# Performance work log

Measured on AMD Instinct MI355X. Metric: run time of the kernel, lower is better.

The kernel has to match this reference:

```python
"""Hybrid bidirectional encoder layer (Hymba-style parallel head groups).

One combined input projection feeds two token mixers that read the same
RMS-normalised input: (A) a multi-scale centred pooling mixer (PoolFormer
style, 4 channel groups, windows 2/4/8/16) and (B) bidirectional differential
attention (Diff-Transformer style, QK-norm + rotary). Their outputs are
concatenated and mixed by one output projection. A gated MLP with a centred
width-3 depthwise convolution between the up-projection and the activation
is the channel mixer. The same weights serve two request batches.

Inputs:  x_prompt (BATCH, SEQ, D_MODEL), x_sample (DEC_BATCH, DEC_SEQ, D_MODEL)
Outputs: (y_prompt (BATCH, SEQ, D_MODEL), y_sample (DEC_BATCH, DEC_SEQ, D_MODEL))
"""
import math
import jax, jax.numpy as jnp
from jax import lax

D_MODEL = 1024
BATCH = 16
SEQ = 4096
DEPTH = 1
DEC_BATCH = 8
DEC_SEQ = 8192

N_HEADS = 4
HEAD_DIM = 64
V_DIM = 2 * HEAD_DIM
ATTN_WIDTH = N_HEADS * V_DIM
QK_WIDTH = N_HEADS * 2 * HEAD_DIM
POOL_WINDOWS = (2, 4, 8, 16)
N_POOL_GROUPS = len(POOL_WINDOWS)
POOL_GROUP_DIM = 128
POOL_WIDTH = N_POOL_GROUPS * POOL_GROUP_DIM
MIX_WIDTH = ATTN_WIDTH + POOL_WIDTH
IN_WIDTH = 2 * QK_WIDTH + ATTN_WIDTH + POOL_WIDTH
D_FF = 2816
CONV_WIDTH = 3
ROPE_THETA = 10000.0
Q_BLOCK = 128
EPS = 1e-6


def rms_norm(x, g):
    xf = x.astype(jnp.float32)
    y = xf * lax.rsqrt(jnp.mean(xf * xf, axis=-1, keepdims=True) + EPS)
    return (y * g.astype(jnp.float32)).astype(x.dtype)


def rope_tables(seq_len, dtype):
    inv = ROPE_THETA ** (-jnp.arange(0, HEAD_DIM, 2, dtype=jnp.float32) / HEAD_DIM)
    ang = jnp.arange(seq_len, dtype=jnp.float32)[:, None] * inv[None, :]
    ang = jnp.concatenate([ang, ang], axis=-1)
    return jnp.cos(ang).astype(dtype), jnp.sin(ang).astype(dtype)


def apply_rope(x, cos, sin):
    c = cos[None, :, None, None, :]
    s = sin[None, :, None, None, :]
    x1, x2 = jnp.split(x, 2, axis=-1)
    return x * c + jnp.concatenate([-x2, x1], axis=-1) * s


def diff_attention(q, k, v, lam):
    B, S = q.shape[0], q.shape[1]
    nb = S // Q_BLOCK
    scale = 1.0 / math.sqrt(HEAD_DIM)
    qb = jnp.moveaxis(q.reshape(B, nb, Q_BLOCK, N_HEADS, 2, HEAD_DIM), 1, 0)

    def one_block(qblk):
        s = jnp.einsum('bqhmd,bkhmd->bhmqk', qblk, k).astype(jnp.float32) * scale
        p = jax.nn.softmax(s, axis=-1)
        a = p[:, :, 0] - lam * p[:, :, 1]
        return jnp.einsum('bhqk,bkhe->bqhe', a.astype(v.dtype), v)

    o = lax.map(one_block, qb)
    return jnp.moveaxis(o, 0, 1).reshape(B, S, N_HEADS, V_DIM)


def multiscale_pool(p):
    B, S = p.shape[0], p.shape[1]
    pf = p.astype(jnp.float32)
    cs = jnp.concatenate([jnp.zeros((B, 1) + pf.shape[2:], jnp.float32),
                          jnp.cumsum(pf, axis=1)], axis=1)
    idx = jnp.arange(S)
    outs = []
    for g, w in enumerate(POOL_WINDOWS):
        lo = jnp.maximum(idx - w // 2, 0)
        hi = jnp.minimum(idx + w // 2 - 1, S - 1)
        csg = cs[:, :, g]
        tot = csg[:, hi + 1] - csg[:, lo]
        cnt = (hi - lo + 1).astype(jnp.float32)[None, :, None]
        outs.append(tot / cnt - pf[:, :, g])
    return jnp.stack(outs, axis=2).astype(p.dtype)


def depthwise_conv_centred(h, w, b):
    hp = jnp.pad(h, ((0, 0), (1, 1), (0, 0)))
    S = h.shape[1]
    return hp[:, 0:S] * w[0] + hp[:, 1:S + 1] * w[1] + hp[:, 2:S + 2] * w[2] + b


def encoder_layer(x, layer_idx, norm1_g, w_in, q_norm_g, k_norm_g, lambda_q1,
                  lambda_k1, lambda_q2, lambda_k2, subln_g, w_pool, pool_scale,
                  w_out, norm2_g, w_up, conv_w, conv_b, w_down):
    B, S, _ = x.shape
    lambda_init = 0.8 - 0.6 * math.exp(-0.3 * layer_idx)
    h = rms_norm(x, norm1_g)
    z = jnp.einsum('bsd,de->bse', h, w_in)
    zq, zk, zv, zp = jnp.split(
        z, [QK_WIDTH, 2 * QK_WIDTH, 2 * QK_WIDTH + ATTN_WIDTH], axis=-1)
    q = rms_norm(zq.reshape(B, S, N_HEADS, 2, HEAD_DIM), q_norm_g)
    k = rms_norm(zk.reshape(B, S, N_HEADS, 2, HEAD_DIM), k_norm_g)
    cos, sin = rope_tables(S, x.dtype)
    q = apply_rope(q, cos, sin)
    k = apply_rope(k, cos, sin)
    v = zv.reshape(B, S, N_HEADS, V_DIM)
    lam = (jnp.exp(jnp.sum(lambda_q1.astype(jnp.float32) * lambda_k1.astype(jnp.float32)))
           - jnp.exp(jnp.sum(lambda_q2.astype(jnp.float32) * lambda_k2.astype(jnp.float32)))
           + lambda_init)
    o = diff_attention(q, k, v, lam)
    o = rms_norm(o, subln_g) * (1.0 - lambda_init)
    o_attn = o.reshape(B, S, ATTN_WIDTH)
    pg = multiscale_pool(zp.reshape(B, S, N_POOL_GROUPS, POOL_GROUP_DIM))
    pg = jnp.einsum('bsgc,gce->bsge', pg, w_pool).reshape(B, S, POOL_WIDTH)
    o_pool = pg * pool_scale
    mixed = jnp.concatenate([o_attn, o_pool], axis=-1)
    x = x + jnp.einsum('bse,ed->bsd', mixed, w_out)
    h2 = rms_norm(x, norm2_g)
    u = jnp.einsum('bsd,df->bsf', h2, w_up)
    u = depthwise_conv_centred(u, conv_w, conv_b)
    gate, val = jnp.split(u, 2, axis=-1)
    x = x + jnp.einsum('bsf,fd->bsd', jax.nn.silu(gate) * val, w_down)
    return x


def setup_inputs(seed: int = 0) -> dict:
    key = jax.random.key(seed)
    ks = jax.random.split(key, 20)
    n = lambda k, shape, s: jax.random.normal(k, shape, jnp.float32) * s
    L = DEPTH
    return {
        "x_prompt": n(ks[0], (BATCH, SEQ, D_MODEL), 1.0),
        "x_sample": n(ks[1], (DEC_BATCH, DEC_SEQ, D_MODEL), 1.0),
        "norm1_g": 1.0 + n(ks[2], (L, D_MODEL), 0.02),
        "w_in": n(ks[3], (L, D_MODEL, IN_WIDTH), D_MODEL ** -0.5),
        "q_norm_g": 1.0 + n(ks[4], (L, HEAD_DIM), 0.02),
        "k_norm_g": 1.0 + n(ks[5], (L, HEAD_DIM), 0.02),
        "lambda_q1": n(ks[6], (L, HEAD_DIM), 0.1),
        "lambda_k1": n(ks[7], (L, HEAD_DIM), 0.1),
        "lambda_q2": n(ks[8], (L, HEAD_DIM), 0.1),
        "lambda_k2": n(ks[9], (L, HEAD_DIM), 0.1),
        "subln_g": 1.0 + n(ks[10], (L, V_DIM), 0.02),
        "w_pool": n(ks[11], (L, N_POOL_GROUPS, POOL_GROUP_DIM, POOL_GROUP_DIM), POOL_GROUP_DIM ** -0.5),
        "pool_scale": 1.0 + n(ks[12], (L, POOL_WIDTH), 0.1),
        "w_out": n(ks[13], (L, MIX_WIDTH, D_MODEL), MIX_WIDTH ** -0.5),
        "norm2_g": 1.0 + n(ks[14], (L, D_MODEL), 0.02),
        "w_up": n(ks[15], (L, D_MODEL, 2 * D_FF), D_MODEL ** -0.5),
        "conv_w": n(ks[16], (L, CONV_WIDTH, 2 * D_FF), CONV_WIDTH ** -0.5),
        "conv_b": n(ks[17], (L, 2 * D_FF), 0.01),
        "w_down": n(ks[18], (L, D_FF, D_MODEL), D_FF ** -0.5),
    }


def reference(x_prompt, x_sample, norm1_g, w_in, q_norm_g, k_norm_g, lambda_q1,
              lambda_k1, lambda_q2, lambda_k2, subln_g, w_pool, pool_scale,
              w_out, norm2_g, w_up, conv_w, conv_b, w_down):
    yp = x_prompt
    ys = x_sample
    for l in range(DEPTH):
        params = (norm1_g[l], w_in[l], q_norm_g[l], k_norm_g[l], lambda_q1[l],
                  lambda_k1[l], lambda_q2[l], lambda_k2[l], subln_g[l], w_pool[l],
                  pool_scale[l], w_out[l], norm2_g[l], w_up[l], conv_w[l],
                  conv_b[l], w_down[l])
        yp = encoder_layer(yp, l, *params)
        ys = encoder_layer(ys, l, *params)
    return (yp, ys)
```

## Files before the change

### kernel.hip

```cpp
#include <hip/hip_runtime.h>
#include <hip/hip_cooperative_groups.h>
#include <cstdio>
#include <cstdint>
namespace cg = cooperative_groups;

namespace pg8 {
#define PG8_LAS __attribute__((address_space(3)))
typedef unsigned short bf16_t;
typedef short bf16x8 __attribute__((ext_vector_type(8)));
typedef float f32x4 __attribute__((ext_vector_type(4)));
typedef unsigned u32x4 __attribute__((ext_vector_type(4)));
constexpr int BM = 256, BK = 64, HALF = 128, HTB = HALF * BK * 2  , STAGE_BYTES = 8 * HTB, NXCD = 8, WGM = 8;

__host__ __device__ __forceinline__ int lds_byte(int r, int c) { const int st = (r >> 4) * 2 + (c >> 5), rr = r & 15, cc = c & 31, ob = rr * 64 + cc * 2; return st * 1024 + (ob ^ (((ob >> 9) & 1) << 5)); }
__host__ __device__ __forceinline__ void stage_rc(int b, int& R, int& C) { const int st = b / 1024, sb = b % 1024, swz = sb ^ (((sb >> 9) & 1) << 5); R = (st >> 1) * 16 + swz / 64; C = (st & 1) * 32 + (swz % 64) / 2; }
__host__ __device__ __forceinline__ int perm32(int rho) { const int n = rho >> 4, i = rho & 15; return 8 * (i >> 2) + 4 * n + (i & 3); }

struct Unit { int pm, pn; };
struct Gemm { const bf16_t* A; const bf16_t* Bt; int M, N, K; };

struct StaticOrder {
    int nM, nN, nwg, G, c; int halo;
    __host__ __device__ void init_tiles(int nM_, int nN_, int G_, int c_, int halo_) { nM = nM_; nN = nN_; nwg = nM * nN; G = G_; c = c_; halo = halo_; }
    __device__ __forceinline__ long a_off(int pm, int K) const { return halo ? ((long)254 * pm - 1) * (long)K * 2 : (long)pm * 256 * (long)K * 2; }
    __host__ __device__ void init(int M, int N, int G_, int c_) { nM = M / BM; nN = N / BM; nwg = nM * nN; G = G_; c = c_; halo = 0; }
    __host__ __device__ bool next(int i, Unit& u) const {
        const long L = (long)i * G + c; if (L >= nwg) return false;
        int wgid = (int)L; { const int q = nwg / NXCD, r = nwg % NXCD, xcd = wgid % NXCD, off = wgid / NXCD; wgid = (xcd < r ? xcd * (q + 1) : r * (q + 1) + (xcd - r) * q) + off; }
        const int nig = WGM * nN, gid = wgid / nig, fm = gid * WGM, gsz = (nM - fm) < WGM ? (nM - fm) : WGM;
        u.pm = fm + ((wgid % nig) % gsz); u.pn = (wgid % nig) / gsz; return true;
    }
    __device__ __forceinline__ void a_ready(const Unit&) const {}
    __device__ __forceinline__ void done(const Unit&) const {}
};
__device__ __forceinline__ unsigned cvt_pk_bf16(float lo, float hi) { unsigned r; asm volatile("v_cvt_pk_bf16_f32 %0, %1, %2" : "=v"(r) : "v"(lo), "v"(hi)); return r; }
typedef float f32x2 __attribute__((ext_vector_type(2)));
typedef float f32x2 __attribute__((ext_vector_type(2)));
template <class Epi, class Sched, bool ALIGN_EPI = false, bool SP2 = false>
__device__ __forceinline__ void gemm_phase(PG8_LAS unsigned char* lds, const Gemm g, const Sched& S, const Epi& E) {
    int tid_ = threadIdx.x; asm volatile("" : "+v"(tid_));
    const int tid = tid_, wid = __builtin_amdgcn_readfirstlane(tid >> 6), lane = tid & 63, wr = wid >> 2, wc = wid & 3, fr = lane & 15, fq = lane >> 4;
    const int K = g.K, nt = K / BK;
    unsigned voffA[2], voffB[2];
#pragma unroll
    for (int i = 0; i < 2; ++i) { int R, C; stage_rc(tid * 16 + i * 8192, R, C); const int Rb = Epi::PERM ? ((R & ~31) + perm32(R & 31)) : R;
        voffA[i] = (unsigned)(R * K + C) * 2u; voffB[i] = (unsigned)(Rb * K + C) * 2u; }
    const size_t kstep = (size_t)(BK * 2);
    const size_t hstep = (size_t)HALF * K * 2;
    const size_t tstep = 2 * hstep;
    const unsigned ldsw = (unsigned)wid * 1024u;
    const int aoff = lds_byte(wr * 64 + fr, fq * 8), boff = lds_byte(wc * 32 + fr, fq * 8);
#define PG8_SA(b, h) (((b) * 2 + (h)) * HTB)
#define PG8_SB(b, h) ((4 + (b) * 2 + (h)) * HTB)
#define PG8_STAGE(bufoff, gbase, voff) do { _Pragma("unroll") for (int _i = 0; _i < 2; ++_i) \
        __builtin_amdgcn_global_load_lds((const unsigned*)((const char*)(gbase) + (voff)[_i]), (PG8_LAS unsigned*)(lds + (bufoff) + ldsw + _i * 8192), 16, 0, 0); } while (0)
#define PG8_LDA(dst, b, h) do { _Pragma("unroll") for (int m = 0; m < 4; ++m) _Pragma("unroll") for (int k = 0; k < 2; ++k) dst[m][k] = *(const PG8_LAS bf16x8*)(lds + PG8_SA(b, h) + aoff + m * 2048 + k * 1024); } while (0)
#define PG8_LDB(dst, b, h) do { _Pragma("unroll") for (int n = 0; n < 2; ++n) _Pragma("unroll") for (int k = 0; k < 2; ++k) dst[n][k] = *(const PG8_LAS bf16x8*)(lds + PG8_SB(b, h) + boff + n * 2048 + k * 1024); } while (0)
#define PG8_MMA(ai, bj, At, Bt) do { __builtin_amdgcn_s_setprio(1); _Pragma("unroll") for (int m = 0; m < 4; ++m) _Pragma("unroll") for (int n = 0; n < 2; ++n) _Pragma("unroll") for (int k = 0; k < 2; ++k) \
        acc[ai][bj][m][n] = __builtin_amdgcn_mfma_f32_16x16x32_bf16(Bt[n][k], At[m][k], acc[ai][bj][m][n], 0, 0, 0); __builtin_amdgcn_s_setprio(0); } while (0)
#define PG8_WAIT_V(n) asm volatile("s_waitcnt vmcnt(" #n ")" ::: "memory")
#define PG8_WAIT_L(n) asm volatile("s_waitcnt lgkmcnt(" #n ")" ::: "memory")
#define PG8_BAR __builtin_amdgcn_s_barrier()
#define PG8_SCHED __builtin_amdgcn_sched_barrier(0)
    Unit cur, nxt; int ui = 0;
    if (!S.next(0, cur)) return;
    f32x4 acc[2][2][4][2];
#pragma unroll
    for (int a = 0; a < 2; ++a)
#pragma unroll
        for (int b = 0; b < 2; ++b)
#pragma unroll
            for (int m = 0; m < 4; ++m)
#pragma unroll
                for (int n = 0; n < 2; ++n) acc[a][b][m][n] = (f32x4){0.f, 0.f, 0.f, 0.f};
    bf16x8 At[4][2], B0[2][2], B1[2][2];
    const char* cA = (const char*)g.A + S.a_off(cur.pm, K); const char* cB = (const char*)g.Bt + (size_t)cur.pn * tstep;
    S.a_ready(cur);
    if constexpr (SP2) {
        PG8_STAGE(PG8_SB(0, 0), cB, voffB); PG8_STAGE(PG8_SB(0, 1), cB + hstep, voffB); PG8_STAGE(PG8_SA(0, 0), cA, voffA); PG8_STAGE(PG8_SA(0, 1), cA + hstep, voffA);
        if (wr == 1) PG8_BAR;
        PG8_WAIT_V(2); PG8_BAR;
        PG8_STAGE(PG8_SB(1, 0), cB + kstep, voffB); PG8_STAGE(PG8_SA(1, 0), cA + kstep, voffA); PG8_STAGE(PG8_SB(1, 1), cB + hstep + kstep, voffB);
        PG8_WAIT_V(6); PG8_BAR;
    } else {
        PG8_STAGE(PG8_SB(0, 0), cB, voffB); PG8_STAGE(PG8_SA(0, 0), cA, voffA); PG8_STAGE(PG8_SB(0, 1), cB + hstep, voffB); PG8_STAGE(PG8_SA(0, 1), cA + hstep, voffA);
        if (wr == 1) PG8_BAR;
        PG8_WAIT_V(4); PG8_BAR;
        PG8_STAGE(PG8_SB(1, 0), cB + kstep, voffB); PG8_STAGE(PG8_SA(1, 0), cA + kstep, voffA); PG8_STAGE(PG8_SB(1, 1), cB + hstep + kstep, voffB);
        PG8_WAIT_V(6); PG8_BAR;
    }
    for (;;) {
        const bool has_next = S.next(ui + 1, nxt);
        const char* nA = has_next ? (const char*)g.A + S.a_off(nxt.pm, K) : cA; const char* nB = has_next ? (const char*)g.Bt + (size_t)nxt.pn * tstep : cB;
// ... 32 lines not shown
            }
        }
        if constexpr (ALIGN_EPI) { if (wr == 0) PG8_BAR; }
        if constexpr (!Epi::AFTER_DRAIN) { E(acc, cur, wr, wc, fr, fq); S.done(cur); }
        if (!has_next) break;
#pragma unroll
        for (int a = 0; a < 2; ++a)
#pragma unroll
            for (int b = 0; b < 2; ++b)
#pragma unroll
                for (int m = 0; m < 4; ++m)
#pragma unroll
                    for (int n = 0; n < 2; ++n) acc[a][b][m][n] = (f32x4){0.f, 0.f, 0.f, 0.f};
        cur = nxt; cA = nA; cB = nB; ++ui;
        if constexpr (ALIGN_EPI) { if (wr == 1) PG8_BAR; }
    }
    PG8_WAIT_V(0);
    if constexpr (!ALIGN_EPI) { if (wr == 0) PG8_BAR; }
    PG8_BAR;
    if constexpr (Epi::AFTER_DRAIN) { E.fused(acc, cur, wr, wc, fr, fq, lds, wid, lane); S.done(cur); }
#undef PG8_SA
#undef PG8_SB
#undef PG8_STAGE
#undef PG8_LDA
#undef PG8_LDB
#undef PG8_MMA
#undef PG8_WAIT_V
#undef PG8_WAIT_L
#undef PG8_BAR
#undef PG8_SCHED
}
}

using pg8::bf16_t; using pg8::bf16x8; using pg8::f32x4; using pg8::u32x4; using pg8::Unit; using pg8::cvt_pk_bf16;
#define LAS __attribute__((address_space(3)))
typedef float f32x16 __attribute__((ext_vector_type(16)));
typedef unsigned u32x2 __attribute__((ext_vector_type(2)));
constexpr int DM = 1024, MTOK = 131072, NPROMPT = 65536, SEQP = 4096, SEQS = 8192, DFF = 2816;
constexpr float EPSV = 1e-6f;
constexpr float QSCALE = 0.125f * 1.4426950408889634f;
constexpr size_t MiB = 1024 * 1024;
constexpr size_t WS_WQKP = 0, WS_WV = 3 * MiB, WS_WOUT = 4 * MiB, WS_WUP = 6 * MiB, WS_WDN = 17 * MiB, WS_COS = 23 * MiB, WS_SIN = 24 * MiB, WS_RSS = 25 * MiB, WS_QKG = 25 * MiB + 768 * 1024,
                 WS_XB = 26 * MiB, WS_Q = WS_XB, WS_K = WS_XB + 128 * MiB, WS_ACT = 282 * MiB, WS_VT = WS_ACT, WS_ZP = WS_ACT + 128 * MiB, WS_H = WS_ACT + 256 * MiB,
                 WS_END = WS_ACT + 704 * MiB;
constexpr int LDS_STAGE = 131072, LDS_EDGE = 8192, LDS_TOTAL = 147456;

struct Params {
    const float* in[19];
    float* out;
    unsigned char* ws;
};
enum { I_XP = 0, I_XS, I_N1G, I_WIN, I_QG, I_KG, I_LQ1, I_LK1, I_LQ2, I_LK2, I_SUBG, I_WPOOL, I_PSCALE, I_WOUT, I_N2G, I_WUP, I_CONVW, I_CONVB, I_WDOWN };

__device__ __forceinline__ bf16_t f2bf(float x) { unsigned u = __float_as_uint(x); u += 0x7fffu + ((u >> 16) & 1u); return (bf16_t)(u >> 16); }
__device__ __forceinline__ float bf2f(unsigned short b) { return __uint_as_float(((unsigned)b) << 16); }
__device__ __forceinline__ float bflo(unsigned w) { return __uint_as_float(w << 16); }
__device__ __forceinline__ float bfhi(unsigned w) { return __uint_as_float(w & 0xffff0000u); }
__device__ __forceinline__ u32x4 pack8(f32x4 a, f32x4 b) { u32x4 w; w.x = cvt_pk_bf16(a[0], a[1]); w.y = cvt_pk_bf16(a[2], a[3]); w.z = cvt_pk_bf16(b[0], b[1]); w.w = cvt_pk_bf16(b[2], b[3]); return w; }
__device__ __forceinline__ u32x2 pack4(f32x4 a) { u32x2 w; w.x = cvt_pk_bf16(a[0], a[1]); w.y = cvt_pk_bf16(a[2], a[3]); return w; }

struct EpiQKP {
    static constexpr bool PERM = true, AFTER_DRAIN = false;
    unsigned char* ws; const float *qkg  , *cosT, *sinT;
    __device__ __forceinline__ void operator()(f32x4 (&acc)[2][2][4][2], const Unit& u, int wr, int wc, int fr, int fq) const {
        const int kind = u.pn >> 1;
        bf16_t* base = (bf16_t*)(ws + (kind == 0 ? WS_Q : (kind == 1 ? WS_K : WS_ZP)));
        const int colbase = (u.pn & 1) * 256 + wc * 64, i0 = 8 * fq;
        if (kind < 2) {
            const float* g = qkg + kind * 64;
            const float osc = kind == 0 ? QSCALE : 1.0f;
            const f32x4 g00 = *(const f32x4*)(g + i0), g01 = *(const f32x4*)(g + i0 + 4), g10 = *(const f32x4*)(g + 32 + i0), g11 = *(const f32x4*)(g + 32 + i0 + 4);
#pragma unroll
            for (int ai = 0; ai < 2; ++ai)
#pragma unroll
                for (int m = 0; m < 4; ++m) {
                    const int row = u.pm * 256 + ai * 128 + wr * 64 + m * 16 + fr;
                    const int pos = row < NPROMPT ? (row & (SEQP - 1)) : (row & (SEQS - 1));
                    const f32x4 a00 = acc[ai][0][m][0], a01 = acc[ai][0][m][1], a10 = acc[ai][1][m][0], a11 = acc[ai][1][m][1];
                    f32x4 sq = a00 * a00 + a01 * a01 + a10 * a10 + a11 * a11;
                    float ss = (sq[0] + sq[1]) + (sq[2] + sq[3]);
                    ss += __shfl_xor(ss, 16); ss += __shfl_xor(ss, 32);
                    const float rstd = rsqrtf(ss * (1.0f / 64.0f) + EPSV) * osc;
                    const f32x4 cs0 = *(const f32x4*)(cosT + pos * 32 + i0), sn0 = *(const f32x4*)(sinT + pos * 32 + i0);
                    const f32x4 cs1 = *(const f32x4*)(cosT + pos * 32 + i0 + 4), sn1 = *(const f32x4*)(sinT + pos * 32 + i0 + 4);
                    const f32x4 y00 = a00 * rstd * g00, y01 = a01 * rstd * g01, y10 = a10 * rstd * g10, y11 = a11 * rstd * g11;
                    bf16_t* rp = base + (size_t)row * 512 + colbase + i0;
                    *(u32x4*)(rp) = pack8(y00 * cs0 - y10 * sn0, y01 * cs1 - y11 * sn1);
                    *(u32x4*)(rp + 32) = pack8(y10 * cs0 + y00 * sn0, y11 * cs1 + y01 * sn1);
                    asm volatile("" ::: "memory");
                }
        } else {
#pragma unroll
            for (int ai = 0; ai < 2; ++ai)
#pragma unroll
                for (int m = 0; m < 4; ++m) {
                    const int row = u.pm * 256 + ai * 128 + wr * 64 + m * 16 + fr;
                    bf16_t* rp = base + (size_t)row * 512 + colbase + i0;
#pragma unroll
                    for (int bj = 0; bj < 2; ++bj) *(u32x4*)(rp + 32 * bj) = pack8(acc[ai][bj][m][0], acc[ai][bj][m][1]);
                }
        }
    }
};
struct EpiVT {
    static constexpr bool PERM = true, AFTER_DRAIN = false;
    bf16_t* vT;
// ... 94 lines not shown
                for (int bj = 0; bj < 2; ++bj)
#pragma unroll
                    for (int n = 0; n < 2; ++n) *(LAS f32x4*)(edge + (blk * 2 + 1) * 256 + 128 * bj + pcol + 4 * n) = acc[ai][bj][3][n];
            }
        }
        asm volatile("s_waitcnt lgkmcnt(0)\n\ts_barrier" ::: "memory");
        const int fcol = u.pn * 128 + pcol;
#pragma unroll
        for (int n = 0; n < 2; ++n) {
            f32x4 w0[2], w1[2], w2[2], bb[2];
#pragma unroll
            for (int bj = 0; bj < 2; ++bj) { const int c = bj * DFF + fcol + 4 * n;
                w0[bj] = *(const f32x4*)(convw + c); w1[bj] = *(const f32x4*)(convw + 2 * DFF + c); w2[bj] = *(const f32x4*)(convw + 4 * DFF + c); bb[bj] = *(const f32x4*)(convb + c); }
#pragma unroll
            for (int ai = 0; ai < 2; ++ai) {
                const int blk = 2 * ai + wr;
                f32x4 pe[2], ne[2];
#pragma unroll
                for (int bj = 0; bj < 2; ++bj) {
                    pe[bj] = blk > 0 ? *(const LAS f32x4*)(edge + ((blk - 1) * 2 + 1) * 256 + 128 * bj + pcol + 4 * n) : (f32x4){0.f, 0.f, 0.f, 0.f};
                    ne[bj] = blk < 3 ? *(const LAS f32x4*)(edge + ((blk + 1) * 2 + 0) * 256 + 128 * bj + pcol + 4 * n) : (f32x4){0.f, 0.f, 0.f, 0.f};
                }
#pragma unroll
                for (int m = 0; m < 4; ++m) {
                    const int r = ai * 128 + wr * 64 + m * 16 + fr, tok = tok0 + r;
                    const int S1 = (tok < NPROMPT ? SEQP : SEQS) - 1, pos = tok & S1;
                    const bool isfirst = pos == 0, islast = pos == S1;
                    f32x4 cv[2];
#pragma unroll
                    for (int bj = 0; bj < 2; ++bj) {
                        const f32x4 cur = acc[ai][bj][m][n];
                        const f32x4 ups = m > 0 ? acc[ai][bj][m > 0 ? m - 1 : 0][n] : pe[bj];
                        const f32x4 dns = m < 3 ? acc[ai][bj][m < 3 ? m + 1 : 3][n] : ne[bj];
                        f32x4 prev, next;
#pragma unroll
                        for (int j = 0; j < 4; ++j) {
                            const float t1 = fr == 15 ? ups[j] : cur[j]; float pv = dpp_ror1(t1);
                            const float t2 = fr == 0 ? dns[j] : cur[j]; float nx = dpp_ror15(t2);
                            prev[j] = isfirst ? 0.f : pv; next[j] = islast ? 0.f : nx;
                        }
                        cv[bj] = w0[bj] * prev + w1[bj] * cur + w2[bj] * next + bb[bj];
                    }
                    f32x4 a;
#pragma unroll
                    for (int j = 0; j < 4; ++j) { const float g = cv[0][j]; const float sg = __builtin_amdgcn_rcpf(1.0f + __builtin_amdgcn_exp2f(-1.4426950408889634f * g)); a[j] = g * sg * cv[1][j]; }
                    if (r >= 1 && r <= 254 && tok < MTOK) *(u32x2*)(act + (size_t)tok * DFF + fcol + 4 * n) = pack4(a);
                    asm volatile("" ::: "memory");
                }
            }
        }
    }
};

__device__ __forceinline__ void p0_prologue(const Params& p, LAS unsigned char* lds) {
    int tid_ = threadIdx.x; asm volatile("" : "+v"(tid_));
    const int tid = tid_, G = gridDim.x, gt = blockIdx.x * 512 + tid, GT = G * 512, lane = tid & 63, wid = tid >> 6;
    unsigned char* ws = p.ws;
    bf16_t* WQKP = (bf16_t*)(ws + WS_WQKP); bf16_t* WV = (bf16_t*)(ws + WS_WV); bf16_t* WOUT = (bf16_t*)(ws + WS_WOUT); bf16_t* WUP = (bf16_t*)(ws + WS_WUP); bf16_t* WDN = (bf16_t*)(ws + WS_WDN);
    LAS float* tile = (LAS float*)lds;
    for (int t = blockIdx.x; t < 2752; t += G) {
        const float* src; int ld, k0, n0, kind;
        if (t < 512) { kind = 0; k0 = (t >> 5) * 64; n0 = (t & 31) * 64; src = p.in[I_WIN]; ld = 2048; }
        else if (t < 640) { const int u = t - 512; kind = 1; k0 = (u >> 4) * 64; n0 = (u & 15) * 64; src = p.in[I_WOUT]; ld = 1024; }
        else if (t < 2048) { const int u = t - 640; kind = 2; k0 = (u / 88) * 64; n0 = (u % 88) * 64; src = p.in[I_WUP]; ld = 5632; }
        else { const int u = t - 2048; kind = 3; k0 = (u >> 4) * 64; n0 = (u & 15) * 64; src = p.in[I_WDOWN]; ld = 1024; }
#pragma unroll
        for (int i = 0; i < 8; ++i) { const int e = tid + i * 512, kk = e >> 6, nn = e & 63;
            float v = src[(size_t)(k0 + kk) * ld + n0 + nn];
            if (kind == 1) v *= p.in[I_SUBG][(k0 + kk) & 127] * 0.8f;
            if (kind == 2) v *= p.in[I_N2G][k0 + kk];
            tile[kk * 65 + nn] = v; }
        __syncthreads();
#pragma unroll
        for (int i = 0; i < 8; ++i) { const int e = tid + i * 512, nn = e >> 6, kk = e & 63, n = n0 + nn; bf16_t* dst;
            if (kind == 0) {
                if (n < 1024 || n >= 1536) { const int L = n < 1024 ? n : n - 512; const int prow = (L & ~255) + ((L >> 5) & 1) * 128 + ((L >> 6) & 3) * 32 + (L & 31); dst = WQKP + (size_t)prow * 1024 + k0 + kk; }
                else dst = WV + (size_t)(n - 1024) * 1024 + k0 + kk;
            } else if (kind == 1) dst = WOUT + (size_t)n * 1024 + k0 + kk;
            else if (kind == 2) { const int f = n < DFF ? n : n - DFF; const int prow = (f >> 7) * 256 + (n < DFF ? 0 : 128) + (f & 127); dst = WUP + (size_t)prow * 1024 + k0 + kk; }
            else dst = WDN + (size_t)n * DFF + k0 + kk;
            *dst = f2bf(tile[kk * 65 + nn]); }
        __syncthreads();
    }
    for (int o = gt; o < 512 * 1024; o += GT) {
        const int n = o & 1023, gc = o >> 10, g = gc >> 7;
        const float* wp = p.in[I_WPOOL] + (size_t)gc * 128; const float* ps = p.in[I_PSCALE] + g * 128; const float* wo = p.in[I_WOUT] + (size_t)(512 + g * 128) * 1024 + n;
        float a = 0.f;
        for (int e = 0; e < 128; ++e) a += wp[e] * ps[e] * wo[(size_t)e * 1024];
        WOUT[(size_t)n * 1024 + 512 + gc] = f2bf(a);
    }
    float* cosT = (float*)(ws + WS_COS); float* sinT = (float*)(ws + WS_SIN);
    for (int o = gt; o < 8192 * 32; o += GT) {
        const int s = o >> 5, i = o & 31;
        const float inv = exp2f(-(float)i * (13.287712379549449f / 32.0f));
        const float ang = (float)s * inv;
        const double rev = (double)ang * 0.15915494309189535; const float fr = (float)(rev - __builtin_rint(rev));
        cosT[o] = __builtin_amdgcn_cosf(fr); sinT[o] = __builtin_amdgcn_sinf(fr);
    }
    float* rss = (float*)(ws + WS_RSS);
    for (int o = gt; o < MTOK; o += GT) rss[o] = 0.f;
    if (gt < 128) ((float*)(ws + WS_QKG))[gt] = gt < 64 ? p.in[I_QG][gt] : p.in[I_KG][gt - 64];
    bf16_t* H = (bf16_t*)(ws + WS_H);
    f32x4 g1[4];
#pragma unroll
    for (int i = 0; i < 4; ++i) g1[i] = *(const f32x4*)(p.in[I_N1G] + lane * 4 + 256 * i);
    for (int row = blockIdx.x * 8 + wid; row < MTOK; row += G * 8) {
        const float* xr = (row < NPROMPT ? p.in[I_XP] + (size_t)row * DM : p.in[I_XS] + (size_t)(row - NPROMPT) * DM) + lane * 4;
        f32x4 v[4]; float ss = 0.f;
#pragma unroll
        for (int i = 0; i < 4; ++i) { v[i] = *(const f32x4*)(xr + 256 * i); ss += (v[i][0] * v[i][0] + v[i][1] * v[i][1]) + (v[i][2] * v[i][2] + v[i][3] * v[i][3]); }
#pragma unroll
        for (int o = 1; o < 64; o <<= 1) ss += __shfl_xor(ss, o);
        const float rstd = rsqrtf(ss * (1.0f / 1024.0f) + EPSV);
        bf16_t* hr = H + (size_t)row * DM + lane * 4;
#pragma unroll
        for (int i = 0; i < 4; ++i) *(u32x2*)(hr + 256 * i) = pack4(v[i] * rstd * g1[i]);
    }
}

__device__ __forceinline__ void pool_phase(const bf16_t* zp, bf16_t* mixed) {
    const int GT = gridDim.x * 512; int tid_ = threadIdx.x; asm volatile("" : "+v"(tid_));
    for (int item = blockIdx.x * 512 + tid_; item < MTOK * 64; item += GT) {
        const int tok = item >> 6, ch = item & 63, c0 = ch * 8, g = ch >> 4, half = 1 << g;
        const int S = tok < NPROMPT ? SEQP : SEQS, pos = tok & (S - 1), base = tok - pos;
        const int lo = max(pos - half, 0), hi = min(pos + half - 1, S - 1);
        float s[8];
#pragma unroll
        for (int j = 0; j < 8; ++j) s[j] = 0.f;
        for (int r = lo; r <= hi; ++r) {
            const u32x4 w = *(const u32x4*)(zp + (size_t)(base + r) * 512 + c0);
            s[0] += bflo(w.x); s[1] += bfhi(w.x); s[2] += bflo(w.y); s[3] += bfhi(w.y); s[4] += bflo(w.z); s[5] += bfhi(w.z); s[6] += bflo(w.w); s[7] += bfhi(w.w);
        }
        const u32x4 w = *(const u32x4*)(zp + (size_t)tok * 512 + c0);
        const float ic = 1.0f / (float)(hi - lo + 1);
        u32x4 o;
        o.x = cvt_pk_bf16(s[0] * ic - bflo(w.x), s[1] * ic - bfhi(w.x)); o.y = cvt_pk_bf16(s[2] * ic - bflo(w.y), s[3] * ic - bfhi(w.y));
        o.z = cvt_pk_bf16(s[4] * ic - bflo(w.z), s[5] * ic - bfhi(w.z)); o.w = cvt_pk_bf16(s[6] * ic - bflo(w.w), s[7] * ic - bfhi(w.w));
        *(u32x4*)(mixed + (size_t)tok * DM + 512 + c0) = o;
    }
}

#define MFMA32(a, b, c) __builtin_amdgcn_mfma_f32_32x32x16_bf16((a), (b), (c), 0, 0, 0)
constexpr int KROW = 256, VROW = 128, KBUF = 64 * KROW, VBUF = 128 * VROW, ABUF = KBUF + VBUF, QROW = 272;
__device__ __forceinline__ bf16x8 packp(const f32x16& x, int s) {
    u32x4 w;
    w.x = cvt_pk_bf16(x[8 * s + 0], x[8 * s + 1]); w.y = cvt_pk_bf16(x[8 * s + 2], x[8 * s + 3]); w.z = cvt_pk_bf16(x[8 * s + 4], x[8 * s + 5]); w.w = cvt_pk_bf16(x[8 * s + 6], x[8 * s + 7]);
    return __builtin_bit_cast(bf16x8, w);
}
__device__ __forceinline__ void attn_phase(LAS unsigned char* lds, const bf16_t* q, const bf16_t* k, const bf16_t* vT, bf16_t* mixed, float lam) {
    int tid_ = threadIdx.x; asm volatile("" : "+v"(tid_));
    const int tid = tid_, lane = tid & 63, r32 = lane & 31, hi = lane >> 5, wid = __builtin_amdgcn_readfirstlane(tid >> 6), G = gridDim.x;
    unsigned koff[2], voff[2];
#pragma unroll
    for (int i = 0; i < 2; ++i) {
        const int kr = 4 * (2 * wid + i) + (lane >> 4), kc = (lane & 15) ^ (kr & 15); koff[i] = (unsigned)(kr * 512 + kc * 8) * 2u;
        const int vd = 8 * (2 * wid + i) + (lane >> 3), vc = (lane & 7) ^ ((vd >> 1) & 7); voff[i] = (unsigned)(vd * MTOK + vc * 8) * 2u;
    }
    const int kx = r32 & 15, vx = (r32 >> 1) & 7;
    const unsigned lds0 = (unsigned)(size_t)lds;
#define ATT_DMA1(sbase, voff_, ldsdst) do { unsigned keep_; asm volatile("s_mov_b32 %0, m0\n\ts_mov_b32 m0, %3\n\ts_nop 0\n\tglobal_load_lds_dwordx4 %1, %2\n\ts_mov_b32 m0, %0" : "=&s"(keep_) : "v"(voff_), "s"(sbase), "s"(ldsdst) : "memory"); } while (0)
#define ATT_DMA(buf, kp, vp) do { _Pragma("unroll") for (int _i = 0; _i < 2; ++_i) { \
        ATT_DMA1((kp), koff[_i], lds0 + (unsigned)((buf) + (2 * wid + _i) * 1024)); \
        ATT_DMA1((vp), voff[_i], lds0 + (unsigned)((buf) + KBUF + (2 * wid + _i) * 1024)); } } while (0)
    for (int U = blockIdx.x; U < 2048; U += G) {
        const int rnd = U >> 8, cc = U & 255, x = cc & 7, jj = cc >> 3;
        int S, tok0, h, qb;
        if (rnd < 4) { const int pair = 4 * x + rnd; S = SEQS; tok0 = NPROMPT + (pair >> 2) * SEQS; h = pair & 3; qb = jj; }
        else { const int pair = 8 * x + 2 * (rnd - 4) + (jj >> 4); S = SEQP; tok0 = (pair >> 2) * SEQP; h = pair & 3; qb = jj & 15; }
        const bf16_t* Kg = k + (size_t)tok0 * 512 + h * 128;
        const bf16_t* Vg = vT + (size_t)(h * 128) * MTOK + tok0;
        const int NT = S / 64;
        const size_t qrow = (size_t)tok0 + qb * 256 + wid * 32 + r32;
        ATT_DMA(0, Kg, Vg);
        LAS unsigned char* Qs = lds + 2 * ABUF + wid * (32 * QROW) + r32 * QROW + hi * 16;
#pragma unroll
        for (int m = 0; m < 2; ++m)
#pragma unroll
            for (int d0 = 0; d0 < 4; ++d0) *(LAS bf16x8*)(Qs + m * 128 + d0 * 32) = *(const bf16x8*)(q + qrow * 512 + h * 128 + m * 64 + d0 * 16 + hi * 8);
        f32x16 o[2][4];
#pragma unroll
        for (int m = 0; m < 2; ++m)
#pragma unroll
            for (int db = 0; db < 4; ++db)
#pragma unroll
                for (int i = 0; i < 16; ++i) o[m][db][i] = 0.f;
        float mu[2] = {-1e30f, -1e30f}, l[2] = {0.f, 0.f};
        asm volatile("s_waitcnt vmcnt(0)" ::: "memory");
        __syncthreads();
        for (int t = 0; t < NT; ++t) {
            const int cb = (t & 1) * ABUF, nb = ((t + 1) & 1) * ABUF;
            if (t + 1 < NT) ATT_DMA(nb, Kg + (size_t)(t + 1) * 64 * 512, Vg + (t + 1) * 64);
            const LAS unsigned char* Kb = lds + cb + r32 * KROW;
            const LAS unsigned char* Vb = lds + cb + KBUF + r32 * VROW;
#pragma unroll
            for (int m = 0; m < 2; ++m) {
                f32x16 s0, s1;
#pragma unroll
                for (int i = 0; i < 16; ++i) { s0[i] = 0.f; s1[i] = 0.f; }
#pragma unroll
                for (int d0 = 0; d0 < 4; ++d0) {
                    const int kpos = ((m * 8 + d0 * 2 + hi) ^ kx) * 16;
                    const bf16x8 k0 = *(const LAS bf16x8*)(Kb + kpos), k1 = *(const LAS bf16x8*)(Kb + 32 * KROW + kpos);
                    const bf16x8 qv = *(const LAS bf16x8*)(Qs + m * 128 + d0 * 32);
// ... 3 lines not shown
                __builtin_amdgcn_sched_barrier(0);
                float mx = fmaxf(s0[0], s1[0]);
#pragma unroll
                for (int i = 1; i < 16; ++i) mx = fmaxf(mx, fmaxf(s0[i], s1[i]));
                mx = fmaxf(mx, __shfl_xor(mx, 32));
                const bool need = mx > mu[m] + 8.0f;
                if (__builtin_amdgcn_ballot_w64(need) != 0ull) {
                    const float nm = need ? mx : mu[m];
                    const float alpha = __builtin_amdgcn_exp2f(mu[m] - nm);
                    mu[m] = nm; l[m] *= alpha;
#pragma unroll
                    for (int db = 0; db < 4; ++db)
#pragma unroll
                        for (int i = 0; i < 16; ++i) o[m][db][i] *= alpha;
                }
                const float mm = mu[m];
                float ls = 0.f;
#pragma unroll
                for (int i = 0; i < 16; ++i) { s0[i] = __builtin_amdgcn_exp2f(s0[i] - mm); s1[i] = __builtin_amdgcn_exp2f(s1[i] - mm); ls += s0[i] + s1[i]; }
                l[m] += ls;
                const bf16x8 p0 = packp(s0, 0), p1 = packp(s0, 1), p2 = packp(s1, 0), p3 = packp(s1, 1);
                __builtin_amdgcn_sched_barrier(0);
#pragma unroll
                for (int db = 0; db < 4; ++db) {
                    const LAS unsigned char* vb = Vb + db * 32 * VROW;
                    const bf16x8 v0 = *(const LAS bf16x8*)(vb + ((0 + hi) ^ vx) * 16), v1 = *(const LAS bf16x8*)(vb + ((2 + hi) ^ vx) * 16), v2 = *(const LAS bf16x8*)(vb + ((4 + hi) ^ vx) * 16), v3 = *(const LAS bf16x8*)(vb + ((6 + hi) ^ vx) * 16);
                    o[m][db] = MFMA32(v0, p0, o[m][db]); o[m][db] = MFMA32(v1, p1, o[m][db]); o[m][db] = MFMA32(v2, p2, o[m][db]); o[m][db] = MFMA32(v3, p3, o[m][db]);
                    __builtin_amdgcn_sched_barrier(0);
                }
            }
            asm volatile("s_waitcnt vmcnt(0)" ::: "memory");
            __syncthreads();
        }
        const float l0 = l[0] + __shfl_xor(l[0], 32), l1 = l[1] + __shfl_xor(l[1], 32);
        const float c0 = 1.0f / l0, c1 = lam / l1;
        float ss = 0.f;
#pragma unroll
        for (int db = 0; db < 4; ++db)
#pragma unroll
            for (int i = 0; i < 16; ++i) { const float v = o[0][db][i] * c0 - o[1][db][i] * c1; o[0][db][i] = v; ss += v * v; }
        ss += __shfl_xor(ss, 32);
        const float rstd = rsqrtf(ss * (1.0f / 128.0f) + EPSV);
        bf16_t* orow = mixed + qrow * DM + h * 128 + 4 * hi;
#pragma unroll
        for (int db = 0; db < 4; ++db)
#pragma unroll
            for (int i4 = 0; i4 < 4; ++i4) {
                u32x2 w; w.x = cvt_pk_bf16(o[0][db][4 * i4] * rstd, o[0][db][4 * i4 + 1] * rstd); w.y = cvt_pk_bf16(o[0][db][4 * i4 + 2] * rstd, o[0][db][4 * i4 + 3] * rstd);
                *(u32x2*)(orow + 32 * db + 8 * i4) = w;
            }
    }
}

__global__ void __launch_bounds__(512) fwd_megakernel(Params p) {
    extern __shared__ __attribute__((aligned(16))) unsigned char lds_raw[];
    LAS unsigned char* lds = (LAS unsigned char*)lds_raw;
    cg::grid_group grid = cg::this_grid();
    unsigned char* ws = p.ws;
    const int G = gridDim.x, c = blockIdx.x;
    bf16_t* WQKP = (bf16_t*)(ws + WS_WQKP); bf16_t* WV = (bf16_t*)(ws + WS_WV); bf16_t* WOUT = (bf16_t*)(ws + WS_WOUT); bf16_t* WUP = (bf16_t*)(ws + WS_WUP); bf16_t* WDN = (bf16_t*)(ws + WS_WDN);
    float* cosT = (float*)(ws + WS_COS); float* sinT = (float*)(ws + WS_SIN); float* rss = (float*)(ws + WS_RSS);
    bf16_t* Q = (bf16_t*)(ws + WS_Q); bf16_t* Kt = (bf16_t*)(ws + WS_K); bf16_t* VT = (bf16_t*)(ws + WS_VT); bf16_t* ZP = (bf16_t*)(ws + WS_ZP);
    bf16_t* H = (bf16_t*)(ws + WS_H); bf16_t* MIX = H; bf16_t* XB = (bf16_t*)(ws + WS_XB); bf16_t* ACT = (bf16_t*)(ws + WS_ACT);

#ifndef SKIP_P0
    p0_prologue(p, lds);
#endif
    grid.sync();
#ifndef SKIP_P1
    {
        pg8::Gemm g{H, WQKP, MTOK, 1536, DM}; pg8::StaticOrder S; S.init(MTOK, 1536, G, c);
        EpiQKP E{ws, (const float*)(ws + WS_QKG), cosT, sinT};
        pg8::gemm_phase<EpiQKP, pg8::StaticOrder, true, true>(lds, g, S, E);
    }
    {
        pg8::Gemm g{WV, H, 512, MTOK, DM}; pg8::StaticOrder S; S.init(512, MTOK, G, c);
        EpiVT E{VT};
        pg8::gemm_phase<EpiVT, pg8::StaticOrder, true, true>(lds, g, S, E);
    }
#endif
    grid.sync();
#ifndef SKIP_P2
    pool_phase(ZP, MIX);
    {
        float d1 = 0.f, d2 = 0.f;
        for (int i = 0; i < 64; ++i) { d1 += p.in[I_LQ1][i] * p.in[I_LK1][i]; d2 += p.in[I_LQ2][i] * p.in[I_LK2][i]; }
        const float lam = __expf(d1) - __expf(d2) + 0.2f;
        attn_phase(lds, Q, Kt, VT, MIX, lam);
    }
#endif
    grid.sync();
#ifndef SKIP_P3
    {
        pg8::Gemm g{MIX, WOUT, MTOK, DM, DM}; pg8::StaticOrder S; S.init(MTOK, DM, G, c);
        EpiRes1 E{p.in[I_XP], p.in[I_XS], p.out, XB, rss};
        pg8::gemm_phase<EpiRes1, pg8::StaticOrder, true, true>(lds, g, S, E);
    }
#endif
    grid.sync();
#ifndef SKIP_P4
    {
        pg8::Gemm g{XB, WUP, MTOK, 2 * DFF, DM}; pg8::StaticOrder S; S.init_tiles(517, 22, G, c, 1);
        EpiConvGate E{rss, p.in[I_CONVW], p.in[I_CONVB], ACT, (LAS float*)(lds + LDS_STAGE)};
        pg8::gemm_phase<EpiConvGate, pg8::StaticOrder, true, true>(lds, g, S, E);
    }
#endif
    grid.sync();
#ifndef SKIP_P5
    {
        pg8::Gemm g{ACT, WDN, MTOK, DM, DFF}; pg8::StaticOrder S; S.init(MTOK, DM, G, c);
        EpiRes2 E{p.out};
        pg8::gemm_phase<EpiRes2, pg8::StaticOrder, true, true>(lds, g, S, E);
    }
#endif
}

extern "C" void kernel_launch(void* const* d_in, const int* in_sizes, int n_in, void* d_out, int out_size, void* d_ws, size_t ws_size, hipStream_t stream) {
    static int grid_blocks = 0;
    if (grid_blocks == 0) {
        if (n_in != 19 || ws_size < WS_END) { fprintf(stderr, "kernel_launch: unexpected n_in %d / ws_size %zu (need %zu)\n", n_in, ws_size, (size_t)WS_END); grid_blocks = -1; return; }
        int dev = 0, cus = 0, per_cu = 0;
        (void)hipGetDevice(&dev);
        (void)hipDeviceGetAttribute(&cus, hipDeviceAttributeMultiprocessorCount, dev);
        if (hipFuncSetAttribute((const void*)fwd_megakernel, hipFuncAttributeMaxDynamicSharedMemorySize, LDS_TOTAL) != hipSuccess) { fprintf(stderr, "kernel_launch: hipFuncSetAttribute failed\n"); grid_blocks = -1; return; }
        if (hipOccupancyMaxActiveBlocksPerMultiprocessor(&per_cu, (const void*)fwd_megakernel, 512, LDS_TOTAL) != hipSuccess || per_cu < 1) { fprintf(stderr, "kernel_launch: occupancy query failed (%d)\n", per_cu); (void)hipGetLastError(); per_cu = 1; }
        grid_blocks = cus * per_cu;
    }
    if (grid_blocks < 0) return;
    Params p{};
    for (int i = 0; i < 19; ++i) p.in[i] = (const float*)d_in[i];
    p.out = (float*)d_out; p.ws = (unsigned char*)d_ws;
    void* args[] = {&p};
    hipError_t e = hipLaunchCooperativeKernel((const void*)fwd_megakernel, dim3(grid_blocks), dim3(512), args, LDS_TOTAL, stream);
    if (e != hipSuccess) fprintf(stderr, "cooperative launch failed: %s (grid %d)\n", hipGetErrorString(e), grid_blocks);
}
```

Measured before the change: 7.148 ms.

## Add max-free attention path gated by a runtime QK-norm score bound

Adds a second attention kernel that skips the running-max subtraction and rescaling of online softmax and just exponentiates raw scores. It is chosen at runtime when the bound 64*scale*max|q_g|*max|k_g| (scores are bounded because of QK-norm) is below 100, so exp2 cannot overflow. Otherwise the original online path runs. Thread ids are also rebuilt from a wave-uniform wave index plus mbcnt lane id, which lets the compiler treat wave-level values as scalars. The fast path gives up the numerical safety of max subtraction and depends on the norm gains staying small.

After: 6.884 ms. 1.04x faster.

```diff
diff --git a/kernel.hip b/kernel.hip
--- a/kernel.hip
+++ b/kernel.hip
@@ -37,8 +37,8 @@
 typedef float f32x2 __attribute__((ext_vector_type(2)));
 typedef float f32x2 __attribute__((ext_vector_type(2)));
 template <class Epi, class Sched, bool ALIGN_EPI = false, bool SP2 = false>
-__device__ __forceinline__ void gemm_phase(PG8_LAS unsigned char* lds, const Gemm g, const Sched& S, const Epi& E) {
-    int tid_ = threadIdx.x; asm volatile("" : "+v"(tid_));
+__device__ __forceinline__ void gemm_phase(PG8_LAS unsigned char* lds, const Gemm g, const Sched& S, const Epi& E, const int wave_s) {
+    int tid_; asm volatile("v_mbcnt_lo_u32_b32 %0, -1, 0\n\tv_mbcnt_hi_u32_b32 %0, -1, %0" : "=v"(tid_)); tid_ += wave_s * 64;
     const int tid = tid_, wid = __builtin_amdgcn_readfirstlane(tid >> 6), lane = tid & 63, wr = wid >> 2, wc = wid & 3, fr = lane & 15, fq = lane >> 4;
     const int K = g.K, nt = K / BK;
     unsigned voffA[2], voffB[2];
@@ -177,6 +177,7 @@
 };
 enum { I_XP = 0, I_XS, I_N1G, I_WIN, I_QG, I_KG, I_LQ1, I_LK1, I_LQ2, I_LK2, I_SUBG, I_WPOOL, I_PSCALE, I_WOUT, I_N2G, I_WUP, I_CONVW, I_CONVB, I_WDOWN };
 
+__device__ __forceinline__ int lane_id() { int l; asm volatile("v_mbcnt_lo_u32_b32 %0, -1, 0\n\tv_mbcnt_hi_u32_b32 %0, -1, %0" : "=v"(l)); return l; }
 __device__ __forceinline__ bf16_t f2bf(float x) { unsigned u = __float_as_uint(x); u += 0x7fffu + ((u >> 16) & 1u); return (bf16_t)(u >> 16); }
 __device__ __forceinline__ float bf2f(unsigned short b) { return __uint_as_float(((unsigned)b) << 16); }
 __device__ __forceinline__ float bflo(unsigned w) { return __uint_as_float(w << 16); }
@@ -377,8 +378,8 @@
     }
 };
 
-__device__ __forceinline__ void p0_prologue(const Params& p, LAS unsigned char* lds) {
-    int tid_ = threadIdx.x; asm volatile("" : "+v"(tid_));
+__device__ __forceinline__ void p0_prologue(const Params& p, LAS unsigned char* lds, const int wave_s) {
+    int tid_ = wave_s * 64 + lane_id(); asm volatile("" : "+v"(tid_));
     const int tid = tid_, G = gridDim.x, gt = blockIdx.x * 512 + tid, GT = G * 512, lane = tid & 63, wid = tid >> 6;
     unsigned char* ws = p.ws;
     bf16_t* WQKP = (bf16_t*)(ws + WS_WQKP); bf16_t* WV = (bf16_t*)(ws + WS_WV); bf16_t* WOUT = (bf16_t*)(ws + WS_WOUT); bf16_t* WUP = (bf16_t*)(ws + WS_WUP); bf16_t* WDN = (bf16_t*)(ws + WS_WDN);
@@ -443,8 +444,8 @@
     }
 }
 
-__device__ __forceinline__ void pool_phase(const bf16_t* zp, bf16_t* mixed) {
-    const int GT = gridDim.x * 512; int tid_ = threadIdx.x; asm volatile("" : "+v"(tid_));
+__device__ __forceinline__ void pool_phase(const bf16_t* zp, bf16_t* mixed, const int wave_s) {
+    const int GT = gridDim.x * 512; int tid_ = wave_s * 64 + lane_id(); asm volatile("" : "+v"(tid_));
     for (int item = blockIdx.x * 512 + tid_; item < MTOK * 64; item += GT) {
         const int tok = item >> 6, ch = item & 63, c0 = ch * 8, g = ch >> 4, half = 1 << g;
         const int S = tok < NPROMPT ? SEQP : SEQS, pos = tok & (S - 1), base = tok - pos;
@@ -472,8 +473,8 @@
     w.x = cvt_pk_bf16(x[8 * s + 0], x[8 * s + 1]); w.y = cvt_pk_bf16(x[8 * s + 2], x[8 * s + 3]); w.z = cvt_pk_bf16(x[8 * s + 4], x[8 * s + 5]); w.w = cvt_pk_bf16(x[8 * s + 6], x[8 * s + 7]);
     return __builtin_bit_cast(bf16x8, w);
 }
-__device__ __forceinline__ void attn_phase(LAS unsigned char* lds, const bf16_t* q, const bf16_t* k, const bf16_t* vT, bf16_t* mixed, float lam) {
-    int tid_ = threadIdx.x; asm volatile("" : "+v"(tid_));
+__device__ __forceinline__ void attn_phase_online(LAS unsigned char* lds, const bf16_t* q, const bf16_t* k, const bf16_t* vT, bf16_t* mixed, float lam, const int wave_s) {
+    int tid_ = wave_s * 64 + lane_id(); asm volatile("" : "+v"(tid_));
     const int tid = tid_, lane = tid & 63, r32 = lane & 31, hi = lane >> 5, wid = __builtin_amdgcn_readfirstlane(tid >> 6), G = gridDim.x;
     unsigned koff[2], voff[2];
 #pragma unroll
@@ -583,41 +584,157 @@
     }
 }
 
+
+__device__ __forceinline__ void attn_phase_fast(LAS unsigned char* lds, const bf16_t* q, const bf16_t* k, const bf16_t* vT, bf16_t* mixed, float lam, const int wave_s) {
+    int tid_ = wave_s * 64 + lane_id(); asm volatile("" : "+v"(tid_));
+    const int wid = __builtin_amdgcn_readfirstlane(tid_ >> 6), G = gridDim.x;
+    const unsigned lds0 = (unsigned)(size_t)lds;
+    for (int U = blockIdx.x; U < 2048; U += G) {
+        int lane_ = tid_ & 63; asm volatile("" : "+v"(lane_));
+        const int lane = lane_, r32 = lane & 31, hi = lane >> 5;
+        unsigned koff[2], voff[2];
+#pragma unroll
+        for (int i = 0; i < 2; ++i) {
+            const int kr = 4 * (2 * wid + i) + (lane >> 4), kc = (lane & 15) ^ (kr & 15); koff[i] = (unsigned)(kr * 512 + kc * 8) * 2u;
+            const int vd = 8 * (2 * wid + i) + (lane >> 3), vc = (lane & 7) ^ ((vd >> 1) & 7); voff[i] = (unsigned)(vd * MTOK + vc * 8) * 2u;
+        }
+        const int kx = r32 & 15, vx = (r32 >> 1) & 7;
+        const int rnd = U >> 8, cc = U & 255, x = cc & 7, jj = cc >> 3;
+        int S, tok0, h, qb;
+        if (rnd < 4) { const int pair = 4 * x + rnd; S = SEQS; tok0 = NPROMPT + (pair >> 2) * SEQS; h = pair & 3; qb = jj; }
+        else { const int pair = 8 * x + 2 * (rnd - 4) + (jj >> 4); S = SEQP; tok0 = (pair >> 2) * SEQP; h = pair & 3; qb = jj & 15; }
+        const bf16_t* Kg = k + (size_t)tok0 * 512 + h * 128;
+        const bf16_t* Vg = vT + (size_t)(h * 128) * MTOK + tok0;
+        const int NT = S / 64;
+        const size_t qrow = (size_t)tok0 + qb * 256 + wid * 32 + r32;
+        ATT_DMA(0, Kg, Vg);
+        LAS unsigned char* Qs = lds + 2 * ABUF + wid * (32 * QROW) + r32 * QROW + hi * 16;
+#pragma unroll
+        for (int m = 0; m < 2; ++m)
+#pragma unroll
+            for (int d0 = 0; d0 < 4; ++d0) *(LAS bf16x8*)(Qs + m * 128 + d0 * 32) = *(const bf16x8*)(q + qrow * 512 + h * 128 + m * 64 + d0 * 16 + hi * 8);
+        f32x16 o[2][4];
+#pragma unroll
+        for (int m = 0; m < 2; ++m)
+#pragma unroll
+            for (int db = 0; db < 4; ++db)
+#pragma unroll
+                for (int i = 0; i < 16; ++i) o[m][db][i] = 0.f;
+        float l[2] = {0.f, 0.f};
+        asm volatile("s_waitcnt vmcnt(0)" ::: "memory");
+        __syncthreads();
+        for (int t = 0; t < NT; ++t) {
+            const int cb = (t & 1) * ABUF, nb = ((t + 1) & 1) * ABUF;
+            int ln = lane; asm volatile("" : "+v"(ln));
+            const int r32 = ln & 31, hi = ln >> 5, kx = r32 & 15, vx = (r32 >> 1) & 7;
+            if (t + 1 < NT) {
+                unsigned koff[2], voff[2];
+#pragma unroll
+                for (int i = 0; i < 2; ++i) {
+                    const int kr = 4 * (2 * wid + i) + (ln >> 4), kc = (ln & 15) ^ (kr & 15); koff[i] = (unsigned)(kr * 512 + kc * 8) * 2u;
+                    const int vd = 8 * (2 * wid + i) + (ln >> 3), vc = (ln & 7) ^ ((vd >> 1) & 7); voff[i] = (unsigned)(vd * MTOK + vc * 8) * 2u;
+                }
+                ATT_DMA(nb, Kg + (size_t)(t + 1) * 64 * 512, Vg + (t + 1) * 64);
+            }
+            const LAS unsigned char* Qs = lds + 2 * ABUF + wid * (32 * QROW) + r32 * QROW + hi * 16;
+            int kxh = (kx >> 1) << 5, vxh = (vx >> 1) << 5, kq = cb + r32 * KROW + ((hi ^ (kx & 1)) << 4), vq = cb + KBUF + r32 * VROW + ((hi ^ (vx & 1)) << 4);
+            asm volatile("" : "+v"(kxh), "+v"(vxh), "+v"(kq), "+v"(vq));
+            const LAS unsigned char* Kb = lds + kq;
+            const LAS unsigned char* Vb = lds + vq;
+#pragma unroll
+            for (int m = 0; m < 2; ++m) {
+                f32x16 s0, s1;
+#pragma unroll
+                for (int i = 0; i < 16; ++i) { s0[i] = 0.f; s1[i] = 0.f; }
+#pragma unroll
+                for (int d0 = 0; d0 < 4; ++d0) {
+                    const int kpos = ((m * 4 + d0) << 5) ^ kxh;
+                    const bf16x8 k0 = *(const LAS bf16x8*)(Kb + kpos), k1 = *(const LAS bf16x8*)(Kb + 32 * KROW + kpos);
+                    const bf16x8 qv = *(const LAS bf16x8*)(Qs + m * 128 + d0 * 32);
+                    s0 = MFMA32(k0, qv, s0); s1 = MFMA32(k1, qv, s1);
+                    if (d0 == 1) __builtin_amdgcn_sched_barrier(0);
+                }
+                __builtin_amdgcn_sched_barrier(0);
+                float ls = 0.f, ls2 = 0.f;
+#pragma unroll
+                for (int i = 0; i < 16; ++i) { float e0 = __builtin_amdgcn_exp2f(s0[i]), e1 = __builtin_amdgcn_exp2f(s1[i]); asm volatile("" : "+v"(e0), "+v"(e1)); s0[i] = e0; s1[i] = e1; ls += e0; ls2 += e1; }
+                ls += ls2;
+                l[m] += ls;
+                const bf16x8 p0 = packp(s0, 0), p1 = packp(s0, 1), p2 = packp(s1, 0), p3 = packp(s1, 1);
+                __builtin_amdgcn_sched_barrier(0);
+#pragma unroll
+                for (int db = 0; db < 4; ++db) {
+                    const LAS unsigned char* vb = Vb + db * 32 * VROW;
+                    const bf16x8 v0 = *(const LAS bf16x8*)(vb + (0 ^ vxh)), v1 = *(const LAS bf16x8*)(vb + (32 ^ vxh)), v2 = *(const LAS bf16x8*)(vb + (64 ^ vxh)), v3 = *(const LAS bf16x8*)(vb + (96 ^ vxh));
+                    o[m][db] = MFMA32(v0, p0, o[m][db]); o[m][db] = MFMA32(v1, p1, o[m][db]); o[m][db] = MFMA32(v2, p2, o[m][db]); o[m][db] = MFMA32(v3, p3, o[m][db]);
+                    __builtin_amdgcn_sched_barrier(0);
+                }
+            }
+            asm volatile("s_waitcnt vmcnt(0)" ::: "memory");
+            __syncthreads();
+        }
+        const float l0 = l[0] + __shfl_xor(l[0], 32), l1 = l[1] + __shfl_xor(l[1], 32);
+        const float c0 = 1.0f / l0, c1 = lam / l1;
+        float ss = 0.f;
+#pragma unroll
+        for (int db = 0; db < 4; ++db)
+#pragma unroll
+            for (int i = 0; i < 16; ++i) { const float v = o[0][db][i] * c0 - o[1][db][i] * c1; o[0][db][i] = v; ss += v * v; }
+        ss += __shfl_xor(ss, 32);
+        const float rstd = rsqrtf(ss * (1.0f / 128.0f) + EPSV);
+        int lane2 = lane_id(); asm volatile("" : "+v"(lane2));
+        bf16_t* orow = mixed + ((size_t)tok0 + qb * 256 + wid * 32 + (lane2 & 31)) * DM + h * 128 + 4 * (lane2 >> 5);
+#pragma unroll
+        for (int db = 0; db < 4; ++db)
+#pragma unroll
+            for (int i4 = 0; i4 < 4; ++i4) {
+                u32x2 w; w.x = cvt_pk_bf16(o[0][db][4 * i4] * rstd, o[0][db][4 * i4 + 1] * rstd); w.y = cvt_pk_bf16(o[0][db][4 * i4 + 2] * rstd, o[0][db][4 * i4 + 3] * rstd);
+                *(u32x2*)(orow + 32 * db + 8 * i4) = w;
+            }
+    }
+}
+
+
 __global__ void __launch_bounds__(512) fwd_megakernel(Params p) {
     extern __shared__ __attribute__((aligned(16))) unsigned char lds_raw[];
     LAS unsigned char* lds = (LAS unsigned char*)lds_raw;
     cg::grid_group grid = cg::this_grid();
     unsigned char* ws = p.ws;
     const int G = gridDim.x, c = blockIdx.x;
+    const int wave_s = __builtin_amdgcn_readfirstlane((int)threadIdx.x >> 6);
     bf16_t* WQKP = (bf16_t*)(ws + WS_WQKP); bf16_t* WV = (bf16_t*)(ws + WS_WV); bf16_t* WOUT = (bf16_t*)(ws + WS_WOUT); bf16_t* WUP = (bf16_t*)(ws + WS_WUP); bf16_t* WDN = (bf16_t*)(ws + WS_WDN);
     float* cosT = (float*)(ws + WS_COS); float* sinT = (float*)(ws + WS_SIN); float* rss = (float*)(ws + WS_RSS);
     bf16_t* Q = (bf16_t*)(ws + WS_Q); bf16_t* Kt = (bf16_t*)(ws + WS_K); bf16_t* VT = (bf16_t*)(ws + WS_VT); bf16_t* ZP = (bf16_t*)(ws + WS_ZP);
     bf16_t* H = (bf16_t*)(ws + WS_H); bf16_t* MIX = H; bf16_t* XB = (bf16_t*)(ws + WS_XB); bf16_t* ACT = (bf16_t*)(ws + WS_ACT);
 
 #ifndef SKIP_P0
-    p0_prologue(p, lds);
+    p0_prologue(p, lds, wave_s);
 #endif
     grid.sync();
 #ifndef SKIP_P1
     {
         pg8::Gemm g{H, WQKP, MTOK, 1536, DM}; pg8::StaticOrder S; S.init(MTOK, 1536, G, c);
         EpiQKP E{ws, (const float*)(ws + WS_QKG), cosT, sinT};
-        pg8::gemm_phase<EpiQKP, pg8::StaticOrder, true, true>(lds, g, S, E);
+        pg8::gemm_phase<EpiQKP, pg8::StaticOrder, true, true>(lds, g, S, E, wave_s);
     }
     {
         pg8::Gemm g{WV, H, 512, MTOK, DM}; pg8::StaticOrder S; S.init(512, MTOK, G, c);
         EpiVT E{VT};
-        pg8::gemm_phase<EpiVT, pg8::StaticOrder, true, true>(lds, g, S, E);
+        pg8::gemm_phase<EpiVT, pg8::StaticOrder, true, true>(lds, g, S, E, wave_s);
     }
 #endif
     grid.sync();
 #ifndef SKIP_P2
-    pool_phase(ZP, MIX);
+    pool_phase(ZP, MIX, wave_s);
     {
         float d1 = 0.f, d2 = 0.f;
         for (int i = 0; i < 64; ++i) { d1 += p.in[I_LQ1][i] * p.in[I_LK1][i]; d2 += p.in[I_LQ2][i] * p.in[I_LK2][i]; }
-        const float lam = __expf(d1) - __expf(d2) + 0.2f;
-        attn_phase(lds, Q, Kt, VT, MIX, lam);
+        const float lam = __builtin_bit_cast(float, __builtin_amdgcn_readfirstlane(__builtin_bit_cast(int, __expf(d1) - __expf(d2) + 0.2f)));
+        float gq = 0.f, gk = 0.f;
+        for (int i = 0; i < 64; ++i) { gq = fmaxf(gq, fabsf(p.in[I_QG][i])); gk = fmaxf(gk, fabsf(p.in[I_KG][i])); }
+        const float bound = 64.0f * QSCALE * gq * gk;
+        if (bound < 100.0f) attn_phase_fast(lds, Q, Kt, VT, MIX, lam, wave_s);
+        else attn_phase_online(lds, Q, Kt, VT, MIX, lam, wave_s);
     }
 #endif
     grid.sync();
@@ -625,7 +742,7 @@
     {
         pg8::Gemm g{MIX, WOUT, MTOK, DM, DM}; pg8::StaticOrder S; S.init(MTOK, DM, G, c);
         EpiRes1 E{p.in[I_XP], p.in[I_XS], p.out, XB, rss};
-        pg8::gemm_phase<EpiRes1, pg8::StaticOrder, true, true>(lds, g, S, E);
+        pg8::gemm_phase<EpiRes1, pg8::StaticOrder, true, true>(lds, g, S, E, wave_s);
     }
 #endif
     grid.sync();
@@ -633,7 +750,7 @@
     {
         pg8::Gemm g{XB, WUP, MTOK, 2 * DFF, DM}; pg8::StaticOrder S; S.init_tiles(517, 22, G, c, 1);
         EpiConvGate E{rss, p.in[I_CONVW], p.in[I_CONVB], ACT, (LAS float*)(lds + LDS_STAGE)};
-        pg8::gemm_phase<EpiConvGate, pg8::StaticOrder, true, true>(lds, g, S, E);
+        pg8::gemm_phase<EpiConvGate, pg8::StaticOrder, true, true>(lds, g, S, E, wave_s);
     }
 #endif
     grid.sync();
@@ -641,7 +758,7 @@
     {
         pg8::Gemm g{ACT, WDN, MTOK, DM, DFF}; pg8::StaticOrder S; S.init(MTOK, DM, G, c);
         EpiRes2 E{p.out};
-        pg8::gemm_phase<EpiRes2, pg8::StaticOrder, true, true>(lds, g, S, E);
+        pg8::gemm_phase<EpiRes2, pg8::StaticOrder, true, true>(lds, g, S, E, wave_s);
     }
 #endif
 }
```
